# Kernel optimization log

Measured on AMD Instinct MI355X. Metric: run time of the kernel, lower is better.

## Reference

```python
import math
import jax, jax.numpy as jnp
from jax import lax

D_MODEL = 1024
BATCH = 16
SEQ = 256
DEPTH = 2
DEC_BATCH = 4
DEC_SEQ = 2048

GRID_W = 64
N_DIR = 2
S5_WIDTH = D_MODEL // 2
S5_GROUP_CH = 16
S5_GROUPS = S5_WIDTH // S5_GROUP_CH
S5_STATE = 64
GLA_WIDTH = D_MODEL // 2
GLA_HEADS = 4
GLA_DV = GLA_WIDTH // GLA_HEADS
GLA_DK = GLA_DV // 2
GLA_KEY_WIDTH = GLA_HEADS * GLA_DK
GLA_GATE_RANK = 16
GLA_GATE_NORM = 16.0
GLA_CHUNK = 32
EPS = 1e-6
IN_WIDTHS = (S5_WIDTH, S5_WIDTH, GLA_KEY_WIDTH, GLA_KEY_WIDTH, GLA_WIDTH, GLA_WIDTH, GLA_GATE_RANK, D_MODEL, D_MODEL)
D_IN = sum(IN_WIDTHS)


def rmsnorm(x, g):
    xf = x.astype(jnp.float32)
    y = xf * lax.rsqrt(jnp.mean(xf * xf, axis=-1, keepdims=True) + EPS)
    return (y * g.astype(jnp.float32)).astype(x.dtype)


def _split_points():
    pts, acc = [], 0
    for w in IN_WIDTHS[:-1]:
        acc += w
        pts.append(acc)
    return pts


def grid_pos_embed(length, dim, dtype):
    rows = length // GRID_W
    quarter = dim // 4
    freqs = jnp.exp(-math.log(10000.0) * jnp.arange(quarter, dtype=jnp.float32) / quarter)

    def sincos(pos):
        ang = pos.astype(jnp.float32)[:, None] * freqs[None, :]
        return jnp.concatenate([jnp.sin(ang), jnp.cos(ang)], axis=-1)

    er = sincos(jnp.arange(rows))
    ec = sincos(jnp.arange(GRID_W))
    pe = jnp.concatenate([jnp.broadcast_to(er[:, None, :], (rows, GRID_W, dim // 2)),
                          jnp.broadcast_to(ec[None, :, :], (rows, GRID_W, dim // 2))], axis=-1)
    return pe.reshape(rows * GRID_W, dim).astype(dtype)


def _lin_combine(e1, e2):
    a1, b1 = e1
    a2, b2 = e2
    return a2 * a1, a2 * b1 + b2


def s5_direction(u, lam_re, lam_im, log_dt, b_c, h0):
    lam = lax.complex(lam_re.astype(jnp.float32), lam_im.astype(jnp.float32))
    dt = jnp.exp(log_dt.astype(jnp.float32))[:, None]
    a_bar = jnp.exp(lam * dt)
    b_bar = ((a_bar - 1.0) / lam)[..., None] * b_c
    bu = jnp.einsum('gpc,blgc->blgp', b_bar, u.astype(jnp.complex64))
    bu = bu.at[:, 0].add(a_bar[None] * h0)
    a = jnp.broadcast_to(a_bar, bu.shape)
    _, h = lax.associative_scan(_lin_combine, (a, bu), axis=1)
    return h


def s5_branch(u, p, h0_re, h0_im):
    bsz, length, _ = u.shape
    uf = u.astype(jnp.float32).reshape(bsz, length, S5_GROUPS, S5_GROUP_CH)
    b_c = lax.complex(p['s5_b_re'].astype(jnp.float32), p['s5_b_im'].astype(jnp.float32))
    c_c = lax.complex(p['s5_c_re'].astype(jnp.float32), p['s5_c_im'].astype(jnp.float32))
    h0 = lax.complex(h0_re.astype(jnp.float32), h0_im.astype(jnp.float32))
    h_f = s5_direction(uf, p['s5_lam_re'][0], p['s5_lam_im'][0], p['s5_log_dt'][0], b_c, h0[:, 0])
    h_b = jnp.flip(s5_direction(jnp.flip(uf, 1), p['s5_lam_re'][1], p['s5_lam_im'][1],
                                p['s5_log_dt'][1], b_c, h0[:, 1]), 1)
    y = jnp.einsum('gcp,blgp->blgc', c_c, h_f + h_b).real.reshape(bsz, length, S5_WIDTH)
    y = y + p['s5_d'].astype(jnp.float32) * uf.reshape(bsz, length, S5_WIDTH)
    y = jax.nn.gelu(y).astype(u.dtype)
    y = y * jax.nn.sigmoid(y @ p['w_glu'] + p['b_glu'])
    h_final = jnp.stack([h_f[:, -1], h_b[:, 0]], axis=1)
    return y, h_final.real, h_final.imag


def gla_chunked(q, k, v, g, s0):
    bsz, length, nh, dk = q.shape
    dv = v.shape[-1]
    n = length // GLA_CHUNK
    q = q.astype(jnp.float32).reshape(bsz, n, GLA_CHUNK, nh, dk)
    k = k.astype(jnp.float32).reshape(bsz, n, GLA_CHUNK, nh, dk)
    v = v.astype(jnp.float32).reshape(bsz, n, GLA_CHUNK, nh, dv)
    g = g.astype(jnp.float32).reshape(bsz, n, GLA_CHUNK, nh, dk)
    b = jnp.cumsum(g, axis=2)
    b_last = b[:, :, -1]
    causal = jnp.tril(jnp.ones((GLA_CHUNK, GLA_CHUNK), dtype=bool))[None, None, :, :, None, None]
    diff = b[:, :, :, None] - b[:, :, None, :]
    decay = jnp.exp(jnp.where(causal, diff, -jnp.inf))
    scores = jnp.einsum('bnihd,bnijhd,bnjhd->bnhij', q, decay, k)
    o_intra = jnp.einsum('bnhij,bnjhe->bnihe', scores, v)
    k_to_end = k * jnp.exp(b_last[:, :, None] - b)
    u_chunk = jnp.einsum('bnjhd,bnjhe->bnhde', k_to_end, v)
    a_chunk = jnp.exp(b_last)

    def step(s, inp):
        a_c, u_c = inp
        return a_c[..., None] * s + u_c, s

    s_final, s_start = lax.scan(step, s0.astype(jnp.float32),
                                (jnp.moveaxis(a_chunk, 1, 0), jnp.moveaxis(u_chunk, 1, 0)))
    s_start = jnp.moveaxis(s_start, 0, 1)
    o_inter = jnp.einsum('bnihd,bnhde->bnihe', q * jnp.exp(b), s_start)
    o = (o_intra + o_inter).reshape(bsz, length, nh, dv)
    return o, s_final


def gla_branch(q_in, k_in, v_in, g_low, p, s0):
    bsz, length, _ = q_in.shape
    q = q_in.reshape(bsz, length, GLA_HEADS, GLA_DK) * (GLA_DK ** -0.5)
    k = k_in.reshape(bsz, length, GLA_HEADS, GLA_DK)
    v = v_in.reshape(bsz, length, GLA_HEADS, GLA_DV)

    def log_decay(d):
        logits = (g_low @ p['gla_wg_up'][d] + p['gla_bg'][d]).astype(jnp.float32)
        return (jax.nn.log_sigmoid(logits) / GLA_GATE_NORM).reshape(bsz, length, GLA_HEADS, GLA_DK)

    o_f, s_f = gla_chunked(q, k, v, log_decay(0), s0[:, 0])
    o_b, s_b = gla_chunked(jnp.flip(q, 1), jnp.flip(k, 1), jnp.flip(v, 1), jnp.flip(log_decay(1), 1), s0[:, 1])
    o = o_f + jnp.flip(o_b, 1)
    o = rmsnorm(o, p['gla_norm_g'].reshape(GLA_HEADS, GLA_DV)).reshape(bsz, length, GLA_WIDTH)
    return o.astype(q_in.dtype), jnp.stack([s_f, s_b], axis=1)


def trunk_layer(x, cond, p, s5_re0, s5_im0, gla0):
    mod = jax.nn.silu(cond) @ p['w_mod'] + p['b_mod']
    shift, scale, gate = jnp.split(mod[:, None, :], 3, axis=-1)
    h = rmsnorm(x, p['norm_g']) * (1.0 + scale) + shift
    proj = h @ p['w_in']
    u_a, gate_a, q, k, v, gate_b, g_low, m_a, m_b = jnp.split(proj, _split_points(), axis=-1)
    y_a, s5_re, s5_im = s5_branch(u_a, p, s5_re0, s5_im0)
    y_a = y_a * jax.nn.silu(gate_a)
    y_b, gla_s = gla_branch(q, k, v, g_low, p, gla0)
    y_b = y_b * jax.nn.silu(gate_b)
    merged = jax.nn.sigmoid(m_a) * (y_a @ p['w_pa']) + jax.nn.sigmoid(m_b) * (y_b @ p['w_pb'])
    x = x + gate * (merged @ p['w_o'])
    return x, s5_re, s5_im, gla_s


def setup_inputs(seed: int = 0) -> dict:
    key = jax.random.key(seed)
    ks = jax.random.split(key, 32)
    nrm = lambda i, shape, s=1.0: s * jax.random.normal(ks[i], shape, jnp.float32)
    d = D_MODEL
    lam_im_base = math.pi * jnp.arange(S5_STATE, dtype=jnp.float32)
    return {
        'x_prompt': nrm(0, (BATCH, SEQ, d)),
        'x_sample': nrm(1, (DEC_BATCH, DEC_SEQ, d)),
        'c': nrm(2, (DEC_BATCH, d)),
        'state_s5_re': nrm(3, (DEC_BATCH, DEPTH, N_DIR, S5_GROUPS, S5_STATE), 0.3),
        'state_s5_im': nrm(4, (DEC_BATCH, DEPTH, N_DIR, S5_GROUPS, S5_STATE), 0.3),
        'state_gla': nrm(5, (DEC_BATCH, DEPTH, N_DIR, GLA_HEADS, GLA_DK, GLA_DV), 0.3),
        'c_ctx': nrm(6, (d,)),
        'norm_g': 1.0 + nrm(7, (DEPTH, d), 0.02),
        'w_mod': nrm(8, (DEPTH, d, 3 * d), d ** -0.5),
        'b_mod': nrm(9, (DEPTH, 3 * d), 0.02),
        'w_in': nrm(10, (DEPTH, d, D_IN), d ** -0.5),
        'gla_wg_up': nrm(11, (DEPTH, N_DIR, GLA_GATE_RANK, GLA_KEY_WIDTH), GLA_GATE_RANK ** -0.5),
        'gla_bg': nrm(12, (DEPTH, N_DIR, GLA_KEY_WIDTH), 0.1),
        'gla_norm_g': 1.0 + nrm(13, (DEPTH, GLA_WIDTH), 0.02),
        's5_lam_re': -0.5 + nrm(14, (DEPTH, N_DIR, S5_GROUPS, S5_STATE), 0.01),
        's5_lam_im': lam_im_base + nrm(15, (DEPTH, N_DIR, S5_GROUPS, S5_STATE), 0.01),
        's5_log_dt': jax.random.uniform(ks[16], (DEPTH, N_DIR, S5_GROUPS), jnp.float32,
                                        math.log(1e-3), math.log(1e-1)),
        's5_b_re': nrm(17, (DEPTH, S5_GROUPS, S5_STATE, S5_GROUP_CH), (2 * S5_GROUP_CH) ** -0.5),
        's5_b_im': nrm(18, (DEPTH, S5_GROUPS, S5_STATE, S5_GROUP_CH), (2 * S5_GROUP_CH) ** -0.5),
        's5_c_re': nrm(19, (DEPTH, S5_GROUPS, S5_GROUP_CH, S5_STATE), S5_STATE ** -0.5),
        's5_c_im': nrm(20, (DEPTH, S5_GROUPS, S5_GROUP_CH, S5_STATE), S5_STATE ** -0.5),
        's5_d': nrm(21, (DEPTH, S5_WIDTH)),
        'w_glu': nrm(22, (DEPTH, S5_WIDTH, S5_WIDTH), S5_WIDTH ** -0.5),
        'b_glu': nrm(23, (DEPTH, S5_WIDTH), 0.02),
        'w_pa': nrm(24, (DEPTH, S5_WIDTH, d), S5_WIDTH ** -0.5),
        'w_pb': nrm(25, (DEPTH, GLA_WIDTH, d), GLA_WIDTH ** -0.5),
        'w_o': nrm(26, (DEPTH, d, d), d ** -0.5),
        'final_norm_g': 1.0 + nrm(27, (d,), 0.02),
    }


def reference(x_prompt, x_sample, c, state_s5_re, state_s5_im, state_gla, c_ctx, norm_g, w_mod, b_mod,
              w_in, gla_wg_up, gla_bg, gla_norm_g, s5_lam_re, s5_lam_im, s5_log_dt, s5_b_re, s5_b_im,
              s5_c_re, s5_c_im, s5_d, w_glu, b_glu, w_pa, w_pb, w_o, final_norm_g):
    bp = x_prompt.shape[0]
    xp = x_prompt
    xs = x_sample + grid_pos_embed(x_sample.shape[1], D_MODEL, x_sample.dtype)[None]
    zero_s5 = jnp.zeros((bp, N_DIR, S5_GROUPS, S5_STATE), jnp.float32)
    zero_gla = jnp.zeros((bp, N_DIR, GLA_HEADS, GLA_DK, GLA_DV), jnp.float32)
    cond_ctx = c_ctx[None]
    new_re, new_im, new_gla = [], [], []
    for l in range(DEPTH):
        p = {'norm_g': norm_g[l], 'w_mod': w_mod[l], 'b_mod': b_mod[l], 'w_in': w_in[l],
             'gla_wg_up': gla_wg_up[l], 'gla_bg': gla_bg[l], 'gla_norm_g': gla_norm_g[l],
             's5_lam_re': s5_lam_re[l], 's5_lam_im': s5_lam_im[l], 's5_log_dt': s5_log_dt[l],
             's5_b_re': s5_b_re[l], 's5_b_im': s5_b_im[l], 's5_c_re': s5_c_re[l], 's5_c_im': s5_c_im[l],
             's5_d': s5_d[l], 'w_glu': w_glu[l], 'b_glu': b_glu[l], 'w_pa': w_pa[l], 'w_pb': w_pb[l],
             'w_o': w_o[l]}
        xp, re_l, im_l, gla_l = trunk_layer(xp, cond_ctx, p, zero_s5, zero_s5, zero_gla)
        new_re.append(re_l)
        new_im.append(im_l)
        new_gla.append(gla_l)
        xs, _, _, _ = trunk_layer(xs, c, p, state_s5_re[:, l], state_s5_im[:, l], state_gla[:, l])
    y_prompt = rmsnorm(xp, final_norm_g)
    y_sample = rmsnorm(xs, final_norm_g)
    new_s5_re = jnp.stack(new_re, axis=1).astype(x_prompt.dtype)
    new_s5_im = jnp.stack(new_im, axis=1).astype(x_prompt.dtype)
    new_gla_state = jnp.stack(new_gla, axis=1).astype(x_prompt.dtype)
    return (y_prompt, y_sample, new_s5_re, new_s5_im, new_gla_state)
```

## Files before the change

### kernel.hip

```cpp
#include <hip/hip_runtime.h>
#include <hip/hip_cooperative_groups.h>
#include <stdint.h>
#include <math.h>
#include <stdio.h>
namespace cg = cooperative_groups;

#ifndef REP_PREP
#define REP_PREP 0
#endif
#ifndef REP_GIN
#define REP_GIN 0
#endif
#ifndef REP_X1
#define REP_X1 0
#endif
#ifndef REP_X2
#define REP_X2 0
#endif
#ifndef REP_Y
#define REP_Y 0
#endif
#ifndef REP_MERGE
#define REP_MERGE 0
#endif
#ifndef REP_SYNC
#define REP_SYNC 0
#endif
#ifndef ONE_LAUNCH
#define ONE_LAUNCH 1
#endif

typedef unsigned short bfu;
typedef __attribute__((ext_vector_type(8))) short bf16x8;
typedef __attribute__((ext_vector_type(16))) float f32x16;
typedef __attribute__((ext_vector_type(2))) __bf16 bf2_t;
typedef __attribute__((ext_vector_type(2))) float f2_t;

#define DI __device__ __forceinline__

constexpr int D = 1024;
constexpr int NTOK = 12288;
constexpr int NPROMPT = 4096;
constexpr int DIN = 4624;
constexpr int DINP = 4864;
constexpr int LDH = 1088;
constexpr int PW = 4112;
constexpr int OFF_GA = 0, OFF_Q = 512, OFF_K = 768, OFF_V = 1024, OFF_GB = 1536, OFF_GL = 2048,
              OFF_MA = 2064, OFF_MB = 3088;
constexpr int NCHUNK = NTOK / 32;
constexpr size_t OUT_RE = (size_t)NTOK * D;
constexpr size_t OUT_IM = OUT_RE + 131072;
constexpr size_t OUT_GLA = OUT_IM + 131072;
constexpr float EPS = 1e-6f;
constexpr int MODH = 2 * 5 * 3072;

struct Params {
  const float *x_prompt, *x_sample, *c, *st_re, *st_im, *st_gla, *c_ctx, *norm_g, *w_mod, *b_mod, *w_in,
      *wg_up, *bg, *gla_norm_g, *lam_re, *lam_im, *log_dt, *b_re, *b_im, *c_re, *c_im, *s5_d, *w_glu,
      *b_glu, *w_pa, *w_pb, *w_o, *final_g;
  float* out;
  bfu *w_inT, *w_gluT, *w_paT, *w_pbT, *w_oT;
  float *mod, *pos_r, *pos_c, *tmp_s5, *tmp_gla;
  bfu *h, *proj, *ys5, *ya, *yb, *merged;
  bfu *ug, *opMG, *opE, *carry;
  float *ebuf, *gla_sloc, *gla_aseg;
  unsigned* bar;
  bfu* gla_o;
};

DI int tid_() { int t = threadIdx.x & 255; asm volatile("" : "+v"(t)); return t; }
#define VHALF ((int)__builtin_amdgcn_readfirstlane((int)(threadIdx.x >> 8)))
#define VBID ((int)(blockIdx.x * 2 + VHALF))
#define NVB ((int)(gridDim.x * 2))
#define VXCD ((int)(blockIdx.x & 7))
#define VJ ((int)((blockIdx.x >> 3) * 2 + VHALF))
#define VNLOC ((int)((gridDim.x >> 3) * 2))
DI float bf2f(bfu v) { return __uint_as_float(((unsigned)v) << 16); }
DI bfu f2bf(float x) { __bf16 b = (__bf16)x; return __builtin_bit_cast(unsigned short, b); }
DI unsigned pack2(float lo, float hi) {
  f2_t v = {lo, hi};
  bf2_t w = __builtin_convertvector(v, bf2_t);
  return __builtin_bit_cast(unsigned, w);
}
DI float sigmoidf_(float x) { return 1.f / (1.f + __expf(-x)); }
DI float siluf_(float x) { return x / (1.f + __expf(-x)); }
DI float geluf_(float x) {
  float u = 0.7978845608028654f * (x + 0.044715f * x * x * x);
  float t = 1.f - 2.f / (__expf(2.f * u) + 1.f);
  return 0.5f * x * (1.f + t);
}
DI float wave_sum(float v) {
#pragma unroll
  for (int o = 32; o >= 1; o >>= 1) v += __shfl_xor(v, o);
  return v;
}
DI void unpack8(const uint4 v, float (&f)[8]) {
  f[0] = __uint_as_float(v.x << 16); f[1] = __uint_as_float(v.x & 0xffff0000u);
  f[2] = __uint_as_float(v.y << 16); f[3] = __uint_as_float(v.y & 0xffff0000u);
  f[4] = __uint_as_float(v.z << 16); f[5] = __uint_as_float(v.z & 0xffff0000u);
  f[6] = __uint_as_float(v.w << 16); f[7] = __uint_as_float(v.w & 0xffff0000u);
}
DI uint4 pack8(const float (&f)[8]) {
  uint4 o;
  o.x = pack2(f[0], f[1]); o.y = pack2(f[2], f[3]); o.z = pack2(f[4], f[5]); o.w = pack2(f[6], f[7]);
  return o;
}
DI int cond_of_tok(int tok) { return tok < NPROMPT ? 0 : 1 + ((tok - NPROMPT) >> 11); }

DI void transpose_tile(const float* __restrict__ src, int K, int N, bfu* __restrict__ dst, int kt, int nt,
                       float* sm, int ldd = 0) {
  if (ldd == 0) ldd = K;
  const int tid = tid_(), c = tid & 63, r4 = tid >> 6;
  const int k0 = kt * 64, n0 = nt * 64;
  float v[16];
  const bool inb = (n0 + c) < N;
#pragma unroll
  for (int i = 0; i < 16; ++i) v[i] = inb ? src[(size_t)(k0 + i * 4 + r4) * N + n0 + c] : 0.f;
#pragma unroll
  for (int i = 0; i < 16; ++i) sm[(i * 4 + r4) * 65 + c] = v[i];
  __syncthreads();
  {
    const int n = tid >> 2, kc = tid & 3;
    float o[16];
#pragma unroll
    for (int i = 0; i < 16; ++i) o[i] = sm[(kc * 16 + i) * 65 + n];
    bfu* dp = dst + (size_t)(n0 + n) * ldd + k0 + kc * 16;
    *(uint4*)dp = pack8(*(float(*)[8])&o[0]);
    *(uint4*)(dp + 8) = pack8(*(float(*)[8])&o[8]);
  }
  __syncthreads();
}

DI void phase_prep(const Params& p, char* smem) {
  float* sm = (float*)smem;
  const int tid = tid_();
  for (int it = VBID; it < 192; it += NVB) {
    const int kh = it & 1, jb = (it >> 1) % 48, l = it / 96;
    float* ssil = sm;
    float* sred = sm + 5 * 512;
    for (int idx = tid; idx < 2560; idx += 256) {
      int ci = idx >> 9, k = (idx & 511) + kh * 512;
      float cv = (ci == 0) ? p.c_ctx[k] : p.c[(ci - 1) * 1024 + k];
      ssil[idx] = cv / (1.f + expf(-cv));
    }
    __syncthreads();
    const int jj = tid & 63, kq = tid >> 6;
    const int j = jb * 64 + jj;
    float acc[5] = {0.f, 0.f, 0.f, 0.f, 0.f};
    const float* wp = p.w_mod + ((size_t)l * 1024 + kh * 512 + kq * 128) * 3072 + j;
#pragma unroll 16
    for (int k = 0; k < 128; ++k) {
      float w = wp[(size_t)k * 3072];
#pragma unroll
      for (int ci = 0; ci < 5; ++ci) acc[ci] += ssil[ci * 512 + kq * 128 + k] * w;
    }
#pragma unroll
    for (int ci = 0; ci < 5; ++ci) sred[(kq * 5 + ci) * 64 + jj] = acc[ci];
    __syncthreads();
    for (int idx = tid; idx < 320; idx += 256) {
      int ci = idx >> 6, j2 = idx & 63;
      float sv = kh == 0 ? p.b_mod[l * 3072 + jb * 64 + j2] : 0.f;
#pragma unroll
      for (int q = 0; q < 4; ++q) sv += sred[(q * 5 + ci) * 64 + j2];
      p.mod[((size_t)(kh * 2 + l) * 5 + ci) * 3072 + jb * 64 + j2] = sv;
    }
    __syncthreads();
  }
  for (int idx = VBID * 256 + tid; idx < 96 * 512; idx += NVB * 256) {
    int r = idx >> 9, i = idx & 511;
    int pos = r < 32 ? r : r - 32;
    int q = i & 255;
    double f = exp(-log(10000.0) * (double)q / 256.0);
    double ang = (double)pos * f;
    float v = (float)((i < 256) ? sin(ang) : cos(ang));
    if (r < 32) p.pos_r[r * 512 + i] = v; else p.pos_c[(r - 32) * 512 + i] = v;
  }
  for (int it = VBID; it < 3584; it += NVB) {
    int l = it / 1792, r = it % 1792;
    if (r < 1216) {
      transpose_tile(p.w_in + (size_t)l * 1024 * DIN, 1024, DIN, p.w_inT + (size_t)l * DINP * LDH, r % 16, r / 16, sm, LDH);
    } else if (r < 1280) {
      r -= 1216;
      transpose_tile(p.w_glu + (size_t)l * 512 * 512, 512, 512, p.w_gluT + (size_t)l * 512 * 512, r % 8, r / 8, sm);
    } else if (r < 1408) {
      r -= 1280;
      transpose_tile(p.w_pa + (size_t)l * 512 * 1024, 512, 1024, p.w_paT + (size_t)l * 1024 * 512, r % 8, r / 8, sm);
    } else if (r < 1536) {
      r -= 1408;
      transpose_tile(p.w_pb + (size_t)l * 512 * 1024, 512, 1024, p.w_pbT + (size_t)l * 1024 * 512, r % 8, r / 8, sm);
    } else {
      r -= 1536;
      transpose_tile(p.w_o + (size_t)l * 1024 * 1024, 1024, 1024, p.w_oT + (size_t)l * 1024 * 1024, r % 16, r / 16, sm);
    }
  }
}

DI void phase_h(const Params& p, int l) {
  const int tid = tid_(), lane = tid & 63, w = tid >> 6;
  for (int it = VBID; it < NTOK / 4; it += NVB) {
    const int tok = it * 4 + w;
    float4 v[4];
    float* xs = p.out + (size_t)tok * D;
    if (l == 0) {
      const float* src = tok < NPROMPT ? p.x_prompt + (size_t)tok * D : p.x_sample + (size_t)(tok - NPROMPT) * D;
#pragma unroll
      for (int i = 0; i < 4; ++i) v[i] = *(const float4*)(src + lane * 4 + 256 * i);
      if (tok >= NPROMPT) {
        int t = (tok - NPROMPT) & 2047, row = t >> 6, col = t & 63;
#pragma unroll
        for (int i = 0; i < 4; ++i) {
          int d = lane * 4 + 256 * i;
          const float* pe = d < 512 ? p.pos_r + row * 512 + d : p.pos_c + col * 512 + (d - 512);
          float4 e = *(const float4*)pe;
          v[i].x += e.x; v[i].y += e.y; v[i].z += e.z; v[i].w += e.w;
        }
      }
#pragma unroll
      for (int i = 0; i < 4; ++i) *(float4*)(xs + lane * 4 + 256 * i) = v[i];
    } else {
#pragma unroll
      for (int i = 0; i < 4; ++i) v[i] = *(const float4*)(xs + lane * 4 + 256 * i);
    }
    float ss = 0.f;
#pragma unroll
    for (int i = 0; i < 4; ++i) ss += v[i].x * v[i].x + v[i].y * v[i].y + v[i].z * v[i].z + v[i].w * v[i].w;
    ss = wave_sum(ss);
    const float rstd = rsqrtf(ss * (1.f / 1024.f) + EPS);
    const float* md = p.mod + (size_t)(l * 5 + cond_of_tok(tok)) * 3072;
    const float* ng = p.norm_g + l * 1024;
#pragma unroll
    for (int i = 0; i < 4; ++i) {
      int d = lane * 4 + 256 * i;
      float4 g = *(const float4*)(ng + d);
      float4 sh = *(const float4*)(md + d);
      float4 sc = *(const float4*)(md + 1024 + d);
      {
        const float4 sh1 = *(const float4*)(md + MODH + d);
        const float4 sc1 = *(const float4*)(md + MODH + 1024 + d);
        sh.x += sh1.x; sh.y += sh1.y; sh.z += sh1.z; sh.w += sh1.w;
        sc.x += sc1.x; sc.y += sc1.y; sc.z += sc1.z; sc.w += sc1.w;
      }
      float a0 = v[i].x * rstd * g.x * (1.f + sc.x) + sh.x;
// ... 375 lines not shown
    const int tau = 4 * r + q;
    int sp;
    bool valid;
    if (d == 0) { sp = tp - tau; valid = sp >= 0; } else { sp = tp + tau; valid = (sp <= 31) && (tau > 0); }
    if (valid) {
      float v[8];
#pragma unroll
      for (int e = 0; e < 8; ++e) {
        float x = sK[((d * 4 + q) * 16 + c) * 16 + ch * 8 + e];
        if (tau == 0) x += sK[((1 * 4 + q) * 16 + c) * 16 + ch * 8 + e];
        v[e] = x;
      }
      *(uint4*)(MG + (size_t)(tp * 16 + c) * 768 + sp * 16 + ch * 8) = pack8(v);
    }
  }
  __syncthreads();
}

DI void phase_s5_gen(const Params& p, int l, char* smem) {
  for (int it = NVB - 1 - VBID; it < 256; it += NVB) s5_gen_item(p, l, it, smem);
}

DI void phase_s5_e(const Params& p, char* smem) {
  for (int q = VJ; q < 24; q += VNLOC) {
    const int g = VXCD * 4 + q / 6, r6 = q % 6, mt = r6 >> 1, nt = r6 & 1;
    f32x16 acc[2][2];
    acc_zero(acc);
    gemm_core(p.ug + ((size_t)g * NCHUNK + mt * 128) * 512, 512, p.opE + ((size_t)g * 256 + nt * 128) * 512, 512, 512,
              smem, acc);
    EPI_LDS({
      float* dst = p.ebuf + ((size_t)g * NCHUNK + mt * 128 + row) * 256 + nt * 128 + c0;
      *(float4*)dst = make_float4(v[0], v[1], v[2], v[3]);
      *(float4*)(dst + 4) = make_float4(v[4], v[5], v[6], v[7]);
    })
  }
}

DI void phase_s5_scan(const Params& p, int l) {
  const int tid = tid_();
  for (int it = VBID; it < 320; it += NVB) {
    const int wi = it * 2 + (tid >> 7);
    const int dir = (tid >> 6) & 1, pp = tid & 63;
    int chunk0, n, b, g;
    bool prompt;
    if (wi < 128) { b = wi >> 5; g = wi & 31; chunk0 = (NPROMPT + b * 2048) >> 5; n = 64; prompt = false; }
    else { int q = wi - 128; b = q >> 5; g = q & 31; chunk0 = (b * 256) >> 5; n = 8; prompt = true; }
    const size_t pi = ((size_t)(l * 2 + dir) * 32 + g) * 64 + pp;
    const float lr = p.lam_re[pi], li = p.lam_im[pi];
    const float dt = expf(p.log_dt[(l * 2 + dir) * 32 + g]);
    const float mag = expf(lr * dt * 32.f);
    float sn, cs;
    sincosf(li * dt * 32.f, &sn, &cs);
    const float are = mag * cs, aim = mag * sn;
    float hre = 0.f, him = 0.f;
    if (!prompt) {
      size_t si = ((size_t)((b * 2 + l) * 2 + dir)) * 2048 + g * 64 + pp;
      hre = p.st_re[si]; him = p.st_im[si];
    }
    const float* eb = p.ebuf + ((size_t)g * NCHUNK + chunk0) * 256 + dir * 128 + pp;
    bfu* cb = p.carry + ((size_t)g * NCHUNK + chunk0) * 256 + dir * 128 + pp;
    for (int k0 = 0; k0 < n; k0 += 8) {
      float er[8], ei[8];
#pragma unroll
      for (int j = 0; j < 8; ++j) {
        const int k = dir == 0 ? k0 + j : n - 1 - (k0 + j);
        er[j] = eb[(size_t)k * 256];
        ei[j] = eb[(size_t)k * 256 + 64];
      }
#pragma unroll
      for (int j = 0; j < 8; ++j) {
        const int k = dir == 0 ? k0 + j : n - 1 - (k0 + j);
        cb[(size_t)k * 256] = f2bf(hre);
        cb[(size_t)k * 256 + 64] = f2bf(him);
        const float nre = are * hre - aim * him + er[j];
        const float nim = are * him + aim * hre + ei[j];
        hre = nre; him = nim;
      }
    }
    if (prompt) {
      size_t oi = ((size_t)((b * 2 + l) * 2 + dir)) * 2048 + g * 64 + pp;
      p.out[OUT_RE + oi] = hre;
      p.out[OUT_IM + oi] = him;
    }
  }
}

DI void phase_s5_y(const Params& p, int l, char* smem) {
  for (int q = VJ; q < 48; q += VNLOC) {
    const int g = VXCD * 4 + q / 12, r12 = q % 12, mt = r12 >> 2, nt = r12 & 3;
    f32x16 acc[2][2];
    acc_zero(acc);
    const bfu* Bm = p.opMG + ((size_t)g * 512 + nt * 128) * 768;
    gemm_core(p.ug + ((size_t)g * NCHUNK + mt * 128) * 512, 512, Bm, 768, 512, smem, acc);
    gemm_core(p.carry + ((size_t)g * NCHUNK + mt * 128) * 256, 256, Bm + 512, 768, 256, smem, acc);
    EPI_LDS({
      const int chunk = mt * 128 + row, nn = nt * 128 + c0, tp = nn >> 4, c = nn & 15;
      const int tok = chunk * 32 + tp;
      float u[8], o[8];
      unpack8(*(const uint4*)(p.ug + ((size_t)g * NTOK + tok) * 16 + c), u);
      const float* dsk = p.s5_d + l * 512 + g * 16 + c;
      _Pragma("unroll") for (int e = 0; e < 8; ++e) o[e] = geluf_(v[e] + dsk[e] * u[e]);
      *(uint4*)(p.ys5 + (size_t)tok * 512 + g * 16 + c) = pack8(o);
    })
  }
}

DI void phase_glu(const Params& p, int l, char* smem) {
  const bfu* W = p.w_gluT + (size_t)l * 512 * 512;
  for (int iter = 0;; ++iter) {
    int mt, nt;
    if (!xcd_tile<96, 4, 12>(iter, mt, nt)) break;
    f32x16 acc[2][2];
    acc_zero(acc);
    gemm_core(p.ys5 + (size_t)mt * 128 * 512, 512, W + (size_t)nt * 128 * 512, 512, 512, smem, acc);
    const int m0 = mt * 128, n0 = nt * 128;
    EPI_LDS({
      const int n = n0 + c0;
      const size_t tk = (size_t)(m0 + row);
      float y[8], ga[8], o[8];
      unpack8(*(const uint4*)(p.ys5 + tk * 512 + n), y);
      unpack8(*(const uint4*)(p.proj + tk * PW + OFF_GA + n), ga);
      const float* bg = p.b_glu + l * 512 + n;
      _Pragma("unroll") for (int e = 0; e < 8; ++e) o[e] = y[e] * sigmoidf_(v[e] + bg[e]) * siluf_(ga[e]);
      *(uint4*)(p.ya + tk * 512 + n) = pack8(o);
    })
  }
}

constexpr int GL_QS = 0;
constexpr int GL_KS = GL_QS + 32 * 144;
constexpr int GL_KHT = GL_KS + 32 * 144;
constexpr int GL_VT = GL_KHT + 64 * 80;
constexpr int GL_PS = GL_VT + 128 * 80;
constexpr int GL_ST = GL_PS + 32 * 80;
constexpr int GL_AV = GL_ST + 128 * 144;
constexpr int GL_TOT = GL_AV + 256;
constexpr int GL_OS = GL_TOT + 1024;
static_assert(GL_OS + 32 * 132 * 4 <= 65536, "gla lds");

DI void gla_segment_info(int seg, int& tok_base, bool& prompt, int& b, int& sidx) {
  if (seg < 16) { prompt = true; b = seg; sidx = 0; tok_base = seg * 256; }
  else { int q = seg - 16; prompt = false; b = q >> 3; sidx = q & 7; tok_base = NPROMPT + b * 2048 + sidx * 256; }
}

template <bool STATE_ONLY>
DI void gla_chain(const Params& p, int l, char* smem, int seg, int hd, int dir) {
  const int tid = tid_(), lane = tid & 63, w = tid >> 6;
  const int fr = lane & 31, hh = lane >> 5;
  int tok_base, b, sidx;
  bool prompt;
  gla_segment_info(seg, tok_base, prompt, b, sidx);
  const int dk = tid & 63, tq = tid >> 6;
  const int dvl = tid & 127, th = tid >> 7;
  float wg[16];
#pragma unroll
  for (int q = 0; q < 16; ++q) wg[q] = p.wg_up[((size_t)(l * 2 + dir) * 16 + q) * 256 + hd * 64 + dk];
  const float bgv = p.bg[(l * 2 + dir) * 256 + hd * 64 + dk];
  float* sAv = (float*)(smem + GL_AV);
  float* sTot = (float*)(smem + GL_TOT);
  float* sOs = (float*)(smem + GL_OS);

  f32x16 S[2];
  {
    const int dvc = 32 * w + fr;
    if (STATE_ONLY || prompt) {
#pragma unroll
      for (int mt = 0; mt < 2; ++mt)
#pragma unroll
        for (int r = 0; r < 16; ++r) S[mt][r] = 0.f;
    } else {
      const float* sp = p.st_gla + ((size_t)(((b * 2 + l) * 2 + dir) * 4 + hd)) * 8192;
#pragma unroll
      for (int mt = 0; mt < 2; ++mt)
#pragma unroll
        for (int r = 0; r < 16; ++r) S[mt][r] = sp[(32 * mt + (r & 3) + 8 * (r >> 2) + 4 * hh) * 128 + dvc];
      const int nprev = dir == 0 ? sidx : 7 - sidx;
      if (nprev > 0) {
        f32x16 cs[2], ns[2];
        float4 ca[8], na[8];
#define GLA_SEG_LOAD(SS, AA, qq)                                                                       \
        {                                                                                              \
          const int sprev_ = dir == 0 ? (qq) : 7 - (qq);                                               \
          const size_t ci_ = (size_t)(((b * 8 + sprev_) * 4 + hd) * 2 + dir);                          \
          const float* sl_ = p.gla_sloc + ci_ * 8192 + dvc;                                            \
          const float* al_ = p.gla_aseg + ci_ * 64 + 4 * hh;                                           \
          _Pragma("unroll") for (int mt = 0; mt < 2; ++mt)                                             \
          _Pragma("unroll") for (int r = 0; r < 16; ++r)                                               \
            SS[mt][r] = sl_[(32 * mt + (r & 3) + 8 * (r >> 2) + 4 * hh) * 128];                        \
          _Pragma("unroll") for (int i = 0; i < 8; ++i) AA[i] = *(const float4*)(al_ + 8 * i);         \
        }
        GLA_SEG_LOAD(cs, ca, 0)
#pragma unroll 1
        for (int q = 0; q < nprev; ++q) {
          if (q + 1 < nprev) GLA_SEG_LOAD(ns, na, q + 1)
#pragma unroll
          for (int mt = 0; mt < 2; ++mt)
#pragma unroll
            for (int qq = 0; qq < 4; ++qq) {
              const float4 av = ca[mt * 4 + qq];
              S[mt][4 * qq + 0] = av.x * S[mt][4 * qq + 0] + cs[mt][4 * qq + 0];
              S[mt][4 * qq + 1] = av.y * S[mt][4 * qq + 1] + cs[mt][4 * qq + 1];
              S[mt][4 * qq + 2] = av.z * S[mt][4 * qq + 2] + cs[mt][4 * qq + 2];
              S[mt][4 * qq + 3] = av.w * S[mt][4 * qq + 3] + cs[mt][4 * qq + 3];
            }
          cs[0] = ns[0]; cs[1] = ns[1];
#pragma unroll
          for (int i = 0; i < 8; ++i) ca[i] = na[i];
        }
      }
    }
  }
  float bsum = 0.f;
  __syncthreads();
  if (!STATE_ONLY) {
    const int dvc = 32 * w + fr;
#pragma unroll
    for (int mt = 0; mt < 2; ++mt)
#pragma unroll
      for (int q = 0; q < 4; ++q) {
        uint2 pk;
        pk.x = pack2(S[mt][4 * q], S[mt][4 * q + 1]);
        pk.y = pack2(S[mt][4 * q + 2], S[mt][4 * q + 3]);
        *(uint2*)(smem + GL_ST + dvc * 144 + (32 * mt + 8 * q + 4 * hh) * 2) = pk;
      }
  }

  uint4 rq = make_uint4(0, 0, 0, 0), rk = rq, rv0 = rq, rv1 = rq, rgl = rq;
#define GLA_ISSUE(nn)                                                                                         \
  {                                                                                                           \
    const int cn_ = dir == 0 ? (nn) : 7 - (nn);                                                               \
    const int c0_ = tok_base + cn_ * 32;                                                                      \
    const int tA = dir == 0 ? (tid >> 3) : 31 - (tid >> 3);                                                   \
    const bfu* prA = p.proj + (size_t)(c0_ + tA) * PW + hd * 64 + (tid & 7) * 8;                              \
    if (!STATE_ONLY) rq = *(const uint4*)(prA + OFF_Q);                                                       \
    rk = *(const uint4*)(prA + OFF_K);                                                                        \
    const int tV0 = dir == 0 ? (tid >> 4) : 31 - (tid >> 4);                                                  \
    const int tV1 = dir == 0 ? (tid >> 4) + 16 : 15 - (tid >> 4);                                             \
    rv0 = *(const uint4*)(p.proj + (size_t)(c0_ + tV0) * PW + OFF_V + hd * 128 + (tid & 15) * 8);             \
    rv1 = *(const uint4*)(p.proj + (size_t)(c0_ + tV1) * PW + OFF_V + hd * 128 + (tid & 15) * 8);             \
    if (tid < 64) {                                                                                           \
      const int tG = dir == 0 ? (tid >> 1) : 31 - (tid >> 1);                                                 \
      rgl = *(const uint4*)(p.proj + (size_t)(c0_ + tG) * PW + OFF_GL + (tid & 1) * 8);                       \
    }                                                                                                         \
  }
  GLA_ISSUE(0)
  char* rawQ = smem + GL_OS;
  char* rawK = smem + GL_OS + 4096;
  char* rawV = smem + GL_OS + 8192;
  char* rawG = smem + GL_PS;

#pragma unroll 1
  for (int n = 0; n < 8; ++n) {
    const int cn = dir == 0 ? n : 7 - n;
    const int ctok0 = tok_base + cn * 32;
    __syncthreads();
    if (!STATE_ONLY) *(uint4*)(rawQ + (tid >> 3) * 128 + (tid & 7) * 16) = rq;
    *(uint4*)(rawK + (tid >> 3) * 128 + (tid & 7) * 16) = rk;
    *(uint4*)(rawV + (tid >> 4) * 256 + (tid & 15) * 16) = rv0;
    *(uint4*)(rawV + ((tid >> 4) + 16) * 256 + (tid & 15) * 16) = rv1;
    if (tid < 64) *(uint4*)(rawG + (tid >> 1) * 32 + (tid & 1) * 16) = rgl;
    if (n + 1 < 8) GLA_ISSUE(n + 1)
    __syncthreads();
    float qv[8], kv[8], bl[8];
    {
      float run = 0.f;
#pragma unroll
      for (int i = 0; i < 8; ++i) {
        const int tau = tq * 8 + i;
        if (!STATE_ONLY) qv[i] = bf2f(*(const bfu*)(rawQ + tau * 128 + dk * 2)) * 0.125f;
        kv[i] = bf2f(*(const bfu*)(rawK + tau * 128 + dk * 2));
        float gl[16];
        unpack8(*(const uint4*)(rawG + tau * 32), *(float(*)[8])&gl[0]);
        unpack8(*(const uint4*)(rawG + tau * 32 + 16), *(float(*)[8])&gl[8]);
        float lg = bgv;
#pragma unroll
        for (int q = 0; q < 16; ++q) lg += gl[q] * wg[q];
        const float ls = fminf(lg, 0.f) - __logf(1.f + __expf(-fabsf(lg)));
        run += ls * (1.f / 16.f);
        bl[i] = run;
      }
      sTot[tq * 64 + dk] = run;
    }
    {
      unsigned pk[8];
#pragma unroll
      for (int i = 0; i < 8; ++i) {
        const int tau0 = th * 16 + 2 * i;
        const unsigned lo = *(const bfu*)(rawV + tau0 * 256 + dvl * 2);
        const unsigned hi = *(const bfu*)(rawV + (tau0 + 1) * 256 + dvl * 2);
        pk[i] = lo | (hi << 16);
      }
      *(uint4*)(smem + GL_VT + dvl * 80 + th * 32) = make_uint4(pk[0], pk[1], pk[2], pk[3]);
      *(uint4*)(smem + GL_VT + dvl * 80 + th * 32 + 16) = make_uint4(pk[4], pk[5], pk[6], pk[7]);
    }
    __syncthreads();
    {
      float off = 0.f, total = 0.f;
#pragma unroll
      for (int q = 0; q < 4; ++q) {
        const float tv = sTot[q * 64 + dk];
        total += tv;
        off += (q < tq) ? tv : 0.f;
      }
      unsigned kh[4];
      float khv[8];
#pragma unroll
      for (int i = 0; i < 8; ++i) {
        const float bb = off + bl[i];
        const int tau = tq * 8 + i;
        if (!STATE_ONLY) {
          *(bfu*)(smem + GL_QS + tau * 144 + dk * 2) = f2bf(qv[i] * __expf(bb));
          *(bfu*)(smem + GL_KS + tau * 144 + dk * 2) = f2bf(kv[i] * __expf(-bb));
        }
        khv[i] = kv[i] * __expf(total - bb);
      }
#pragma unroll
      for (int i = 0; i < 4; ++i) kh[i] = pack2(khv[2 * i], khv[2 * i + 1]);
      *(uint4*)(smem + GL_KHT + dk * 80 + tq * 16) = make_uint4(kh[0], kh[1], kh[2], kh[3]);
      if (tq == 0) { sAv[dk] = __expf(total); bsum += total; }
    }
    __syncthreads();
    f32x16 o;
    if (!STATE_ONLY) {
      f32x16 sc;
#pragma unroll
      for (int r = 0; r < 16; ++r) sc[r] = 0.f;
#pragma unroll
      for (int s4 = 0; s4 < 4; ++s4) {
        bf16x8 a = *(const bf16x8*)(smem + GL_QS + fr * 144 + (16 * s4 + 8 * hh) * 2);
        bf16x8 bq = *(const bf16x8*)(smem + GL_KS + fr * 144 + (16 * s4 + 8 * hh) * 2);
        sc = __builtin_amdgcn_mfma_f32_32x32x16_bf16(a, bq, sc, 0, 0, 0);
      }
#pragma unroll
      for (int rr = 0; rr < 4; ++rr) {
        float val = w == 0 ? sc[rr] : (w == 1 ? sc[4 + rr] : (w == 2 ? sc[8 + rr] : sc[12 + rr]));
        const int i = rr + 8 * w + 4 * hh;
        val = (fr <= i) ? val : 0.f;
        *(bfu*)(smem + GL_PS + i * 80 + fr * 2) = f2bf(val);
      }
      __syncthreads();
#pragma unroll
      for (int r = 0; r < 16; ++r) o[r] = 0.f;
    }
    {
      const int dvc = 32 * w + fr;
      bf16x8 vb0 = *(const bf16x8*)(smem + GL_VT + dvc * 80 + (8 * hh) * 2);
      bf16x8 vb1 = *(const bf16x8*)(smem + GL_VT + dvc * 80 + (16 + 8 * hh) * 2);
      if (!STATE_ONLY) {
        bf16x8 pa0 = *(const bf16x8*)(smem + GL_PS + fr * 80 + (8 * hh) * 2);
        bf16x8 pa1 = *(const bf16x8*)(smem + GL_PS + fr * 80 + (16 + 8 * hh) * 2);
        o = __builtin_amdgcn_mfma_f32_32x32x16_bf16(pa0, vb0, o, 0, 0, 0);
        o = __builtin_amdgcn_mfma_f32_32x32x16_bf16(pa1, vb1, o, 0, 0, 0);
#pragma unroll
        for (int s4 = 0; s4 < 4; ++s4) {
          bf16x8 a = *(const bf16x8*)(smem + GL_QS + fr * 144 + (16 * s4 + 8 * hh) * 2);
          bf16x8 sb = *(const bf16x8*)(smem + GL_ST + dvc * 144 + (16 * s4 + 8 * hh) * 2);
          o = __builtin_amdgcn_mfma_f32_32x32x16_bf16(a, sb, o, 0, 0, 0);
        }
      }
#pragma unroll
      for (int mt = 0; mt < 2; ++mt) {
        f32x16 U;
#pragma unroll
        for (int r = 0; r < 16; ++r) U[r] = 0.f;
        bf16x8 ka0 = *(const bf16x8*)(smem + GL_KHT + (32 * mt + fr) * 80 + (8 * hh) * 2);
        bf16x8 ka1 = *(const bf16x8*)(smem + GL_KHT + (32 * mt + fr) * 80 + (16 + 8 * hh) * 2);
        U = __builtin_amdgcn_mfma_f32_32x32x16_bf16(ka0, vb0, U, 0, 0, 0);
        U = __builtin_amdgcn_mfma_f32_32x32x16_bf16(ka1, vb1, U, 0, 0, 0);
#pragma unroll
        for (int q = 0; q < 4; ++q) {
          const float4 av = *(const float4*)(sAv + 32 * mt + 8 * q + 4 * hh);
          S[mt][4 * q + 0] = av.x * S[mt][4 * q + 0] + U[4 * q + 0];
          S[mt][4 * q + 1] = av.y * S[mt][4 * q + 1] + U[4 * q + 1];
          S[mt][4 * q + 2] = av.z * S[mt][4 * q + 2] + U[4 * q + 2];
          S[mt][4 * q + 3] = av.w * S[mt][4 * q + 3] + U[4 * q + 3];
          if (!STATE_ONLY) {
            uint2 pk;
            pk.x = pack2(S[mt][4 * q], S[mt][4 * q + 1]);
            pk.y = pack2(S[mt][4 * q + 2], S[mt][4 * q + 3]);
            *(uint2*)(smem + GL_ST + dvc * 144 + (32 * mt + 8 * q + 4 * hh) * 2) = pk;
          }
        }
      }
      if (!STATE_ONLY) {
#pragma unroll
        for (int r = 0; r < 16; ++r) sOs[((r & 3) + 8 * (r >> 2) + 4 * hh) * 132 + dvc] = o[r];
      }
    }
    __syncthreads();
    if (!STATE_ONLY) {
      const int t = tid >> 3, part = tid & 7;
      const int tau = dir == 0 ? t : 31 - t;
      const size_t tok = (size_t)(ctok0 + t);
      float ov[16];
#pragma unroll
      for (int q = 0; q < 4; ++q) {
        const float4 x = *(const float4*)(sOs + tau * 132 + part * 16 + 4 * q);
        ov[4 * q] = x.x; ov[4 * q + 1] = x.y; ov[4 * q + 2] = x.z; ov[4 * q + 3] = x.w;
      }
      bfu* op = p.gla_o + ((size_t)dir * NTOK + tok) * 512 + hd * 128 + part * 16;
      *(uint4*)op = pack8(*(float(*)[8])&ov[0]);
      *(uint4*)(op + 8) = pack8(*(float(*)[8])&ov[8]);
    }
  }
  const int dvc = 32 * w + fr;
  if (STATE_ONLY) {
    const size_t ci = (size_t)(((b * 8 + sidx) * 4 + hd) * 2 + dir);
    float* sl = p.gla_sloc + ci * 8192;
#pragma unroll
    for (int mt = 0; mt < 2; ++mt)
#pragma unroll
      for (int r = 0; r < 16; ++r) sl[(32 * mt + (r & 3) + 8 * (r >> 2) + 4 * hh) * 128 + dvc] = S[mt][r];
    if (tq == 0) p.gla_aseg[ci * 64 + dk] = __expf(bsum);
  } else if (prompt) {
    float* op = p.out + OUT_GLA + ((size_t)(((b * 2 + l) * 2 + dir) * 4 + hd)) * 8192;
#pragma unroll
    for (int mt = 0; mt < 2; ++mt)
#pragma unroll
      for (int r = 0; r < 16; ++r) op[(32 * mt + (r & 3) + 8 * (r >> 2) + 4 * hh) * 128 + dvc] = S[mt][r];
  }
  __syncthreads();
}

DI void phase_gla_pass1(const Params& p, int l, char* smem) {
  for (int it = NVB - 1 - VBID; it < 256; it += NVB) {
    const int dir = it & 1, hd = (it >> 1) & 3, seg = 16 + (it >> 3);
    gla_chain<true>(p, l, smem, seg, hd, dir);
  }
}
DI void phase_gla_main(const Params& p, int l, char* smem) {
  for (int it = NVB - 1 - VBID; it < 384; it += NVB) {
    const int dir = it & 1, hd = (it >> 1) & 3, seg = it >> 3;
    gla_chain<false>(p, l, smem, seg, hd, dir);
  }
}
DI void phase_gla_norm(const Params& p, int l) {
  const int tid = tid_(), lane = tid & 63, w = tid >> 6;
  for (int it = VBID; it < NTOK / 4; it += NVB) {
    const int tok = it * 4 + w;
    float a[8], b[8], gt[8], res[8];
    unpack8(*(const uint4*)(p.gla_o + (size_t)tok * 512 + lane * 8), a);
    unpack8(*(const uint4*)(p.gla_o + ((size_t)NTOK + tok) * 512 + lane * 8), b);
    unpack8(*(const uint4*)(p.proj + (size_t)tok * PW + OFF_GB + lane * 8), gt);
    float ss = 0.f;
#pragma unroll
    for (int e = 0; e < 8; ++e) { a[e] += b[e]; ss += a[e] * a[e]; }
    ss += __shfl_xor(ss, 1); ss += __shfl_xor(ss, 2); ss += __shfl_xor(ss, 4); ss += __shfl_xor(ss, 8);
    const float rs = rsqrtf(ss * (1.f / 128.f) + EPS);
    const float* g = p.gla_norm_g + l * 512 + lane * 8;
#pragma unroll
    for (int e = 0; e < 8; ++e) res[e] = a[e] * rs * g[e] * siluf_(gt[e]);
    *(uint4*)(p.yb + (size_t)tok * 512 + lane * 8) = pack8(res);
  }
}

DI void phase_merge(const Params& p, int l, char* smem) {
  const bfu* WA = p.w_paT + (size_t)l * 1024 * 512;
  const bfu* WB = p.w_pbT + (size_t)l * 1024 * 512;
  for (int iter = 0;; ++iter) {
    int mt, nt;
    if (!tile256(iter, 4, mt, nt)) break;
    const int m0 = mt * 256, n0 = nt * 256;
    f32x4 acc[2][2][4][2];
    acc256_zero(acc);
    gemm256(p.ya, 512, WA, 512, 512, m0, n0, (bfu*)smem, acc);
    uint4 pg[8], pq[8];
#define MERGE_PRE1 pg[it_] = *(const uint4*)(p.proj + (size_t)(m0 + row) * PW + OFF_MA + n0 + c0);
#define MERGE_PRE2 pg[it_] = *(const uint4*)(p.proj + (size_t)(m0 + row) * PW + OFF_MB + n0 + c0); \
                   pq[it_] = *(const uint4*)(p.merged + (size_t)(m0 + row) * D + n0 + c0);
    EPI256P(MERGE_PRE1, {
      float ma[8], o[8];
      unpack8(pg[it_], ma);
      _Pragma("unroll") for (int e = 0; e < 8; ++e) o[e] = sigmoidf_(ma[e]) * v[e];
      *(uint4*)(p.merged + (size_t)(m0 + row) * D + n0 + c0) = pack8(o);
    })
    acc256_zero(acc);
    gemm256(p.yb, 512, WB, 512, 512, m0, n0, (bfu*)smem, acc);
    EPI256P(MERGE_PRE2, {
      float mb[8], o[8], pr[8];
      unpack8(pg[it_], mb);
      uint4* mp = (uint4*)(p.merged + (size_t)(m0 + row) * D + n0 + c0);
      unpack8(pq[it_], pr);
      _Pragma("unroll") for (int e = 0; e < 8; ++e) o[e] = pr[e] + sigmoidf_(mb[e]) * v[e];
      *mp = pack8(o);
    })
  }
}

DI void phase_out(const Params& p, int l, char* smem) {
  const bfu* W = p.w_oT + (size_t)l * 1024 * 1024;
  for (int iter = 0;; ++iter) {
    int mt, nt;
    if (!tile256(iter, 4, mt, nt)) break;
    const int m0 = mt * 256, n0 = nt * 256;
    f32x4 acc[2][2][4][2];
    acc256_zero(acc);
    gemm256(p.merged, D, W, 1024, 1024, m0, n0, (bfu*)smem, acc);
    const float* gate = p.mod + (size_t)(l * 5 + cond_of_tok(m0)) * 3072 + 2048;
    float4 px0[8], px1[8];
#define OUT_PRE px0[it_] = *(const float4*)(p.out + (size_t)(m0 + row) * D + n0 + c0); \
                px1[it_] = *(const float4*)(p.out + (size_t)(m0 + row) * D + n0 + c0 + 4);
    EPI256P(OUT_PRE, {
      float* xp = p.out + (size_t)(m0 + row) * D + n0 + c0;
      const float* gp = gate + n0 + c0;
      float4 x0 = px0[it_], x1 = px1[it_];
      float4 g0 = *(const float4*)gp, g1 = *(const float4*)(gp + 4);
      {
        const float4 h0 = *(const float4*)(gp + MODH), h1 = *(const float4*)(gp + MODH + 4);
        g0.x += h0.x; g0.y += h0.y; g0.z += h0.z; g0.w += h0.w;
        g1.x += h1.x; g1.y += h1.y; g1.z += h1.z; g1.w += h1.w;
      }
      x0.x += g0.x * v[0]; x0.y += g0.y * v[1]; x0.z += g0.z * v[2]; x0.w += g0.w * v[3];
      x1.x += g1.x * v[4]; x1.y += g1.y * v[5]; x1.z += g1.z * v[6]; x1.w += g1.w * v[7];
      *(float4*)xp = x0; *(float4*)(xp + 4) = x1;
    })
  }
}

DI void phase_final(const Params& p) {
  const int tid = tid_(), lane = tid & 63, w = tid >> 6;
  for (int it = VBID; it < NTOK / 4; it += NVB) {
    const int tok = it * 4 + w;
    float* xs = p.out + (size_t)tok * D;
    float4 v[4];
#pragma unroll
    for (int i = 0; i < 4; ++i) v[i] = *(const float4*)(xs + lane * 4 + 256 * i);
    float ss = 0.f;
#pragma unroll
    for (int i = 0; i < 4; ++i) ss += v[i].x * v[i].x + v[i].y * v[i].y + v[i].z * v[i].z + v[i].w * v[i].w;
    ss = wave_sum(ss);
    const float rstd = rsqrtf(ss * (1.f / 1024.f) + EPS);
#pragma unroll
    for (int i = 0; i < 4; ++i) {
      float4 g = *(const float4*)(p.final_g + lane * 4 + 256 * i);
      float4 o;
      o.x = v[i].x * rstd * g.x; o.y = v[i].y * rstd * g.y; o.z = v[i].z * rstd * g.z; o.w = v[i].w * rstd * g.w;
      *(float4*)(xs + lane * 4 + 256 * i) = o;
    }
  }
}

#define XB_TMO      128
#define XB_XCNT(j)  (256  + 64 * (j))
#define XB_XSUB(j)  (1280 + 64 * (j))
#define XB_XGEN(j)  (2304 + 64 * (j))
#define XB_TOP      3328
#define XB_TOPGEN   3392
#define XCD_BAR_WORDS 3456
#define XB_SPIN_CAP (1u << 18)
#define LAS __attribute__((address_space(3)))
DI unsigned xb_ld(unsigned* p) { return __hip_atomic_load(p, __ATOMIC_RELAXED, __HIP_MEMORY_SCOPE_AGENT); }
DI unsigned xb_add(unsigned* p, unsigned v) { return __hip_atomic_fetch_add(p, v, __ATOMIC_RELAXED, __HIP_MEMORY_SCOPE_AGENT); }
DI unsigned xb_xcc_id() { return (unsigned)__builtin_amdgcn_s_getreg((3 << 11) | 20) & 0xFu; }
#define XB_SPIN(cond, bar) do { unsigned _sp = 0; while (cond) { __builtin_amdgcn_s_sleep(1); \
    if ((++_sp & 255u) == 0u) { if (xb_ld(&(bar)[XB_TMO])) break; if (_sp > XB_SPIN_CAP) { atomicAdd(&(bar)[XB_TMO], 1u); break; } } } } while (0)
struct XcdBarrier { unsigned* bar; unsigned x; volatile LAS unsigned* st; };
DI XcdBarrier xcd_barrier_post(unsigned* bar, volatile LAS unsigned* st) {
  XcdBarrier b; b.bar = bar; b.x = xb_xcc_id(); b.st = st;
  if (threadIdx.x == 0) (void)xb_add(&bar[XB_XCNT(b.x)], 1u);
  return b;
}
DI void xcd_barrier_complete(unsigned* bar, unsigned x, unsigned& nloc, unsigned& nx) {
  const unsigned G = gridDim.x * gridDim.y * gridDim.z;
  unsigned sum, cnt, mine, sp = 0u;
  for (;;) {
    sum = 0u; cnt = 0u; mine = 0u;
// ... 144 lines not shown
```

Baseline: 1.014 ms.

## Compute GLA forget-gate logits with MFMA and drop a block barrier

The per-chunk low-rank forget-gate projection (16-dim code times weights) moves from a scalar FMA loop to one 32x32x16 bf16 MFMA per wave. The within-chunk cumulative log-decay is then built from lane shuffles across the MFMA output layout rather than through shared memory, which removes one __syncthreads per chunk. Sigmoid, SiLU and GELU switch to the hardware exp2, rcp and log builtins. In exchange the gate weights are rounded to bf16, which costs some accuracy, and the thread-to-element mapping changes for the decayed Q/K writes.

```diff
diff --git a/kernel.hip b/kernel.hip
--- a/kernel.hip
+++ b/kernel.hip
@@ -82,12 +82,16 @@
   bf2_t w = __builtin_convertvector(v, bf2_t);
   return __builtin_bit_cast(unsigned, w);
 }
-DI float sigmoidf_(float x) { return 1.f / (1.f + __expf(-x)); }
-DI float siluf_(float x) { return x / (1.f + __expf(-x)); }
+DI float exp2f_(float x) { return __builtin_amdgcn_exp2f(x); }
+DI float sigmoidf_(float x) { return __builtin_amdgcn_rcpf(1.f + exp2f_(-1.44269504f * x)); }
+DI float siluf_(float x) { return x * sigmoidf_(x); }
 DI float geluf_(float x) {
   float u = 0.7978845608028654f * (x + 0.044715f * x * x * x);
-  float t = 1.f - 2.f / (__expf(2.f * u) + 1.f);
+  float t = 1.f - 2.f * __builtin_amdgcn_rcpf(exp2f_(2.88539008f * u) + 1.f);
   return 0.5f * x * (1.f + t);
+}
+DI float logsigmoidf_(float x) {
+  return fminf(x, 0.f) - 0.69314718f * __builtin_amdgcn_logf(1.f + exp2f_(-1.44269504f * fabsf(x)));
 }
 DI float wave_sum(float v) {
 #pragma unroll
@@ -769,10 +773,19 @@
   gla_segment_info(seg, tok_base, prompt, b, sidx);
   const int dk = tid & 63, tq = tid >> 6;
   const int dvl = tid & 127, th = tid >> 7;
-  float wg[16];
-#pragma unroll
-  for (int q = 0; q < 16; ++q) wg[q] = p.wg_up[((size_t)(l * 2 + dir) * 16 + q) * 256 + hd * 64 + dk];
-  const float bgv = p.bg[(l * 2 + dir) * 256 + hd * 64 + dk];
+  const int jw = w & 1, thw = w >> 1, dkm = 32 * jw + fr;
+  bf16x8 wgB;
+  {
+    unsigned wp[4];
+#pragma unroll
+    for (int e = 0; e < 4; ++e) {
+      const float w0 = p.wg_up[((size_t)(l * 2 + dir) * 16 + 8 * hh + 2 * e) * 256 + hd * 64 + dkm];
+      const float w1 = p.wg_up[((size_t)(l * 2 + dir) * 16 + 8 * hh + 2 * e + 1) * 256 + hd * 64 + dkm];
+      wp[e] = pack2(w0, w1);
+    }
+    wgB = __builtin_bit_cast(bf16x8, make_uint4(wp[0], wp[1], wp[2], wp[3]));
+  }
+  const float bgv = p.bg[(l * 2 + dir) * 256 + hd * 64 + dkm];
   float* sAv = (float*)(smem + GL_AV);
   float* sTot = (float*)(smem + GL_TOT);
   float* sOs = (float*)(smem + GL_OS);
@@ -878,25 +891,53 @@
     if (tid < 64) *(uint4*)(rawG + (tid >> 1) * 32 + (tid & 1) * 16) = rgl;
     if (n + 1 < 8) GLA_ISSUE(n + 1)
     __syncthreads();
-    float qv[8], kv[8], bl[8];
     {
-      float run = 0.f;
-#pragma unroll
-      for (int i = 0; i < 8; ++i) {
-        const int tau = tq * 8 + i;
-        if (!STATE_ONLY) qv[i] = bf2f(*(const bfu*)(rawQ + tau * 128 + dk * 2)) * 0.125f;
-        kv[i] = bf2f(*(const bfu*)(rawK + tau * 128 + dk * 2));
-        float gl[16];
-        unpack8(*(const uint4*)(rawG + tau * 32), *(float(*)[8])&gl[0]);
-        unpack8(*(const uint4*)(rawG + tau * 32 + 16), *(float(*)[8])&gl[8]);
-        float lg = bgv;
-#pragma unroll
-        for (int q = 0; q < 16; ++q) lg += gl[q] * wg[q];
-        const float ls = fminf(lg, 0.f) - __logf(1.f + __expf(-fabsf(lg)));
-        run += ls * (1.f / 16.f);
-        bl[i] = run;
-      }
-      sTot[tq * 64 + dk] = run;
+      f32x16 lg;
+#pragma unroll
+      for (int r = 0; r < 16; ++r) lg[r] = 0.f;
+      const bf16x8 ga = *(const bf16x8*)(rawG + fr * 32 + hh * 16);
+      lg = __builtin_amdgcn_mfma_f32_32x32x16_bf16(ga, wgB, lg, 0, 0, 0);
+      float ls[16], gsum[4], psum[4];
+#pragma unroll
+      for (int r = 0; r < 16; ++r) {
+        const float x = lg[r] + bgv;
+        ls[r] = logsigmoidf_(x) * (1.f / 16.f);
+      }
+#pragma unroll
+      for (int q = 0; q < 4; ++q) {
+        gsum[q] = ls[4 * q] + ls[4 * q + 1] + ls[4 * q + 2] + ls[4 * q + 3];
+        psum[q] = __shfl_xor(gsum[q], 32);
+      }
+      float off[4], run = 0.f;
+#pragma unroll
+      for (int q = 0; q < 4; ++q) {
+        off[q] = run + (hh ? psum[q] : 0.f);
+        run += gsum[q] + psum[q];
+      }
+      const float total = run;
+#pragma unroll
+      for (int qq = 0; qq < 2; ++qq) {
+        float khv[4];
+        float acc_b = 0.f;
+#pragma unroll
+        for (int i = 0; i < 4; ++i) {
+          const float lsv = thw == 0 ? ls[4 * qq + i] : ls[8 + 4 * qq + i];
+          const float offv = thw == 0 ? off[qq] : off[2 + qq];
+          acc_b += lsv;
+          const float bb = offv + acc_b;
+          const int tau = 16 * thw + 8 * qq + 4 * hh + i;
+          const float kvv = bf2f(*(const bfu*)(rawK + tau * 128 + dkm * 2));
+          if (!STATE_ONLY) {
+            const float qvv = bf2f(*(const bfu*)(rawQ + tau * 128 + dkm * 2)) * 0.125f;
+            *(bfu*)(smem + GL_QS + tau * 144 + dkm * 2) = f2bf(qvv * __expf(bb));
+            *(bfu*)(smem + GL_KS + tau * 144 + dkm * 2) = f2bf(kvv * __expf(-bb));
+          }
+          khv[i] = kvv * __expf(total - bb);
+        }
+        uint2 kh; kh.x = pack2(khv[0], khv[1]); kh.y = pack2(khv[2], khv[3]);
+        *(uint2*)(smem + GL_KHT + dkm * 80 + (16 * thw + 8 * qq + 4 * hh) * 2) = kh;
+      }
+      if (thw == 0 && hh == 0) { sAv[dkm] = __expf(total); bsum += total; }
     }
     {
       unsigned pk[8];
@@ -909,32 +950,6 @@
       }
       *(uint4*)(smem + GL_VT + dvl * 80 + th * 32) = make_uint4(pk[0], pk[1], pk[2], pk[3]);
       *(uint4*)(smem + GL_VT + dvl * 80 + th * 32 + 16) = make_uint4(pk[4], pk[5], pk[6], pk[7]);
-    }
-    __syncthreads();
-    {
-      float off = 0.f, total = 0.f;
-#pragma unroll
-      for (int q = 0; q < 4; ++q) {
-        const float tv = sTot[q * 64 + dk];
-        total += tv;
-        off += (q < tq) ? tv : 0.f;
-      }
-      unsigned kh[4];
-      float khv[8];
-#pragma unroll
-      for (int i = 0; i < 8; ++i) {
-        const float bb = off + bl[i];
-        const int tau = tq * 8 + i;
-        if (!STATE_ONLY) {
-          *(bfu*)(smem + GL_QS + tau * 144 + dk * 2) = f2bf(qv[i] * __expf(bb));
-          *(bfu*)(smem + GL_KS + tau * 144 + dk * 2) = f2bf(kv[i] * __expf(-bb));
-        }
-        khv[i] = kv[i] * __expf(total - bb);
-      }
-#pragma unroll
-      for (int i = 0; i < 4; ++i) kh[i] = pack2(khv[2 * i], khv[2 * i + 1]);
-      *(uint4*)(smem + GL_KHT + dk * 80 + tq * 16) = make_uint4(kh[0], kh[1], kh[2], kh[3]);
-      if (tq == 0) { sAv[dk] = __expf(total); bsum += total; }
     }
     __syncthreads();
     f32x16 o;
@@ -1028,7 +1043,7 @@
     for (int mt = 0; mt < 2; ++mt)
 #pragma unroll
       for (int r = 0; r < 16; ++r) sl[(32 * mt + (r & 3) + 8 * (r >> 2) + 4 * hh) * 128 + dvc] = S[mt][r];
-    if (tq == 0) p.gla_aseg[ci * 64 + dk] = __expf(bsum);
+    if (thw == 0 && hh == 0) p.gla_aseg[ci * 64 + dkm] = __expf(bsum);
   } else if (prompt) {
     float* op = p.out + OUT_GLA + ((size_t)(((b * 2 + l) * 2 + dir) * 4 + hd)) * 8192;
 #pragma unroll
```

Measured after the change: 964.0 us. 1.05x faster.
